# Kernel tuning notes

Measured on AMD Instinct MI355X. Metric: run time of the kernel, lower is better.

## Reference

```python
import jax, jax.numpy as jnp
from jax import lax
import numpy as np

D_MODEL = 1024
BATCH = 16
SEQ = 256
DEPTH = 2
DEC_BATCH = 4
DEC_SEQ = 1024

F32 = jnp.float32
GRID_W = 64
N_MIXERS = 4
W_GRP = D_MODEL // N_MIXERS
N_HEADS = 4
HEAD_V = W_GRP // N_HEADS
HGRN_DK = HEAD_V
GLA_DK = HEAD_V // 2
GLA_RANK = 16
GLA_NORMALIZER = 16.0
RG_BLOCKS = N_HEADS
RG_BLOCK = W_GRP // RG_BLOCKS
RG_CONV = 4
RG_C = 8.0
SCONV_W = 3
D_FF = 4 * D_MODEL
CHUNK = 32
EPS = 1e-6
F_FLOOR = 1e-20
SPLIT_SIZES = (
    N_HEADS * HGRN_DK, N_HEADS * HEAD_V, N_HEADS * HGRN_DK, N_HEADS * HGRN_DK, W_GRP,
    N_HEADS * GLA_DK, N_HEADS * GLA_DK, W_GRP, W_GRP, GLA_RANK, GLA_RANK,
    W_GRP, W_GRP,
    W_GRP, W_GRP, W_GRP,
)
PROJ_W = sum(SPLIT_SIZES)


def rmsnorm(x, g):
    xf = x.astype(F32)
    y = xf * lax.rsqrt(jnp.mean(xf * xf, axis=-1, keepdims=True) + EPS)
    return (y * g.astype(F32)).astype(x.dtype)


def to_heads(t):
    b, l, _ = t.shape
    return t.reshape(b, l, N_HEADS, -1).transpose(0, 2, 1, 3)


def head_norm_gate(o, g, gain):
    b, h, l, dv = o.shape
    o = o.transpose(0, 2, 1, 3)
    o = o * lax.rsqrt(jnp.mean(o * o, axis=-1, keepdims=True) + EPS)
    o = o.reshape(b, l, h * dv) * gain.astype(F32)
    return (o * jax.nn.silu(g.astype(F32))).astype(g.dtype)


def chunk_gla(q, k, v, log_a, s0):
    b, h, l, dk = q.shape
    dv = v.shape[-1]
    n = l // CHUNK
    q = q.reshape(b, h, n, CHUNK, dk)
    k = k.reshape(b, h, n, CHUNK, dk)
    v = v.reshape(b, h, n, CHUNK, dv)
    cum = jnp.cumsum(log_a.reshape(b, h, n, CHUNK, dk), axis=3)
    last = cum[:, :, :, -1:, :]
    causal = jnp.tril(jnp.ones((CHUNK, CHUNK), dtype=bool))[:, :, None]
    diff = cum[:, :, :, :, None, :] - cum[:, :, :, None, :, :]
    decay = jnp.where(causal, jnp.exp(jnp.minimum(diff, 0.0)), 0.0)
    scores = jnp.einsum('bhntd,bhnsd,bhntsd->bhnts', q, k, decay)
    o_intra = jnp.einsum('bhnts,bhnse->bhnte', scores, v)
    ds = jnp.einsum('bhncd,bhnce->bhnde', k * jnp.exp(last - cum), v)
    a_chunk = jnp.exp(last[:, :, :, 0, :])

    def step(s, inp):
        a_n, ds_n = inp
        return a_n[..., None] * s + ds_n, s

    s_final, s_in = lax.scan(step, s0, (jnp.moveaxis(a_chunk, 2, 0), jnp.moveaxis(ds, 2, 0)))
    s_in = jnp.moveaxis(s_in, 0, 2)
    o_inter = jnp.einsum('bhntd,bhnde->bhnte', q * jnp.exp(cum), s_in)
    return (o_intra + o_inter).reshape(b, h, l, dv), s_final


def bidirectional_gla(q, v, ks, log_as, s0):
    outs, finals = [], []
    for d in range(2):
        qd, kd, vd, ad = q, ks[d], v, log_as[d]
        if d == 1:
            qd, kd, vd, ad = (jnp.flip(t, axis=2) for t in (qd, kd, vd, ad))
        o, sf = chunk_gla(qd, kd, vd, ad, s0[:, d].astype(F32))
        outs.append(jnp.flip(o, axis=2) if d == 1 else o)
        finals.append(sf)
    return outs[0] + outs[1], jnp.stack(finals, axis=1)


def hgrn2_mixer(q, i, f_fwd, f_bwd, g, lb, norm_g, s0):
    qh = to_heads(q.astype(F32))
    vh = to_heads(i.astype(F32))
    lb = lb.astype(F32)
    ks, las = [], []
    for d, fl in enumerate((f_fwd, f_bwd)):
        f = lb[d] + (1.0 - lb[d]) * jax.nn.sigmoid(fl.astype(F32))
        log_f = jnp.log(jnp.maximum(f, F_FLOOR))
        ks.append(to_heads(1.0 - f))
        las.append(to_heads(log_f))
    o, sf = bidirectional_gla(qh, vh, ks, las, s0)
    return head_norm_gate(o, g, norm_g), sf


def gla_mixer(q, k, v, g, a_fwd, a_bwd, wa2, ba2, norm_g, s0):
    qh = to_heads(q.astype(F32)) * (GLA_DK ** -0.5)
    kh = to_heads(k.astype(F32))
    vh = to_heads(v.astype(F32))
    las = [to_heads(jax.nn.log_sigmoid((a @ wa2[d] + ba2[d]).astype(F32)) / GLA_NORMALIZER)
           for d, a in enumerate((a_fwd, a_bwd))]
    o, sf = bidirectional_gla(qh, vh, [kh, kh], las, s0)
    return head_norm_gate(o, g, norm_g), sf


def causal_conv(u, w, bias):
    l = u.shape[1]
    kw = w.shape[0]
    up = jnp.pad(u, ((0, 0), (kw - 1, 0), (0, 0)))
    out = bias
    for j in range(kw):
        out = out + up[:, j:j + l] * w[j]
    return out


def block_diag(x, w, bias):
    b, l, _ = x.shape
    y = jnp.einsum('blnc,ncd->blnd', x.reshape(b, l, RG_BLOCKS, RG_BLOCK), w.astype(F32))
    return y.reshape(b, l, W_GRP) + bias.astype(F32)


def rglru_scan(x, r, ig, lam, h0):
    log_a = -RG_C * r * jax.nn.softplus(-lam)
    a = jnp.exp(log_a)
    bx = jnp.sqrt(-jnp.expm1(2.0 * log_a)) * (ig * x)
    bx = bx.at[:, 0].add(a[:, 0] * h0)

    def combine(e1, e2):
        a1, b1 = e1
        a2, b2 = e2
        return a1 * a2, a2 * b1 + b2

    _, h = lax.associative_scan(combine, (a, bx), axis=1)
    return h, h[:, -1]


def rglru_mixer(u, gate, conv_w, conv_b, w_r, b_r, w_i, b_i, lam, h0):
    u = u.astype(F32)
    outs, finals = [], []
    for d in range(2):
        ud = jnp.flip(u, axis=1) if d == 1 else u
        xc = causal_conv(ud, conv_w[d].astype(F32), conv_b[d].astype(F32))
        r = jax.nn.sigmoid(block_diag(xc, w_r[d], b_r[d]))
        ig = jax.nn.sigmoid(block_diag(xc, w_i[d], b_i[d]))
        h, hf = rglru_scan(xc, r, ig, lam[d].astype(F32), h0[:, d].astype(F32))
        outs.append(jnp.flip(h, axis=1) if d == 1 else h)
        finals.append(hf)
    y = (outs[0] + outs[1]) * jax.nn.gelu(gate.astype(F32))
    return y.astype(gate.dtype), jnp.stack(finals, axis=1)


def short_conv_mixer(bg, cg, v, w, rows):
    u = cg * v
    b, l, ch = u.shape
    u = u.reshape(b, rows, l // rows, ch)
    pad = SCONV_W // 2
    up = jnp.pad(u, ((0, 0), (0, 0), (pad, pad), (0, 0)))
    seg = l // rows
    y = up[:, :, 0:seg] * w[0]
    for j in range(1, SCONV_W):
        y = y + up[:, :, j:j + seg] * w[j]
    return bg * y.reshape(b, l, ch)


def trunk_layer(x, mod, rows, s_hgrn, s_gla, s_rg, lb, norm1_g, norm2_g, w_in, w_out,
                hgrn_norm_g, gla_wa2, gla_ba2, gla_norm_g, rg_conv_w, rg_conv_b,
                rg_w_r, rg_b_r, rg_w_i, rg_b_i, rg_lambda, sconv_w, mlp_w1, mlp_w2):
    shift1, scale1, gate1, shift2, scale2, gate2 = jnp.split(mod[:, None, :], 6, axis=-1)
    h = rmsnorm(x, norm1_g) * (1 + scale1) + shift1
    proj = h @ w_in
    points = np.cumsum(SPLIT_SIZES)[:-1].tolist()
    (a_q, a_i, a_ff, a_fb, a_g, b_q, b_k, b_v, b_g, b_af, b_ab,
     c_x, c_g, d_b, d_c, d_v) = jnp.split(proj, points, axis=-1)
    o_a, sf_a = hgrn2_mixer(a_q, a_i, a_ff, a_fb, a_g, lb, hgrn_norm_g, s_hgrn)
    o_b, sf_b = gla_mixer(b_q, b_k, b_v, b_g, b_af, b_ab, gla_wa2, gla_ba2, gla_norm_g, s_gla)
    o_c, sf_c = rglru_mixer(c_x, c_g, rg_conv_w, rg_conv_b, rg_w_r, rg_b_r, rg_w_i, rg_b_i,
                            rg_lambda, s_rg)
    o_d = short_conv_mixer(d_b, d_c, d_v, sconv_w, rows)
    mix = jnp.concatenate([o_a, o_b, o_c, o_d], axis=-1) @ w_out
    x = x + gate1 * mix
    h2 = rmsnorm(x, norm2_g) * (1 + scale2) + shift2
    ff = jnp.square(jax.nn.relu(h2 @ mlp_w1)) @ mlp_w2
    x = x + gate2 * ff
    return x, sf_a, sf_b, sf_c


def setup_inputs(seed: int = 0) -> dict:
    key = jax.random.key(seed)
    ks = jax.random.split(key, 32)
    D = D_MODEL

    def nrm(k, shape, s):
        return jax.random.normal(k, shape, F32) * s

    def gain(k, shape):
        return 1.0 + 0.1 * jax.random.normal(k, shape, F32)

    u = jax.random.uniform(ks[29], (DEPTH, 2, W_GRP), F32, 0.9, 0.999)
    p_a = u ** (1.0 / RG_C)
    rg_lambda = jnp.log(p_a) - jnp.log1p(-p_a)
    return {
        'x_prompt': nrm(ks[0], (BATCH, SEQ, D), 1.0),
        'x_sample': nrm(ks[1], (DEC_BATCH, DEC_SEQ, D), 1.0),
        'state_hgrn': nrm(ks[2], (DEC_BATCH, DEPTH, 2, N_HEADS, HGRN_DK, HEAD_V), 0.5),
        'state_gla': nrm(ks[3], (DEC_BATCH, DEPTH, 2, N_HEADS, GLA_DK, HEAD_V), 0.5),
        'state_rglru': nrm(ks[4], (DEC_BATCH, DEPTH, 2, W_GRP), 0.5),
        'c': nrm(ks[5], (DEC_BATCH, D), 1.0),
        'c_ctx': nrm(ks[6], (D,), 1.0),
        'norm1_g': gain(ks[7], (DEPTH, D)),
        'norm2_g': gain(ks[8], (DEPTH, D)),
        'ada_w': nrm(ks[9], (DEPTH, D, 6 * D), 0.3 * D ** -0.5),
        'ada_b': nrm(ks[10], (DEPTH, 6 * D), 0.02),
        'w_in': nrm(ks[11], (DEPTH, D, PROJ_W), D ** -0.5),
        'w_out': nrm(ks[12], (DEPTH, D, D), D ** -0.5),
        'hgrn_lb_logits': nrm(ks[13], (DEPTH, 2, W_GRP), 1.0),
        'hgrn_norm_g': gain(ks[14], (DEPTH, W_GRP)),
        'gla_wa2': nrm(ks[15], (DEPTH, 2, GLA_RANK, N_HEADS * GLA_DK), GLA_RANK ** -0.5),
        'gla_ba2': nrm(ks[16], (DEPTH, 2, N_HEADS * GLA_DK), 0.1),
        'gla_norm_g': gain(ks[17], (DEPTH, W_GRP)),
        'rg_conv_w': nrm(ks[18], (DEPTH, 2, RG_CONV, W_GRP), RG_CONV ** -0.5),
        'rg_conv_b': nrm(ks[19], (DEPTH, 2, W_GRP), 0.02),
        'rg_w_r': nrm(ks[20], (DEPTH, 2, RG_BLOCKS, RG_BLOCK, RG_BLOCK), RG_BLOCK ** -0.5),
        'rg_b_r': nrm(ks[21], (DEPTH, 2, W_GRP), 0.02),
        'rg_w_i': nrm(ks[22], (DEPTH, 2, RG_BLOCKS, RG_BLOCK, RG_BLOCK), RG_BLOCK ** -0.5),
        'rg_b_i': nrm(ks[23], (DEPTH, 2, W_GRP), 0.02),
        'rg_lambda': rg_lambda,
        'sconv_w': nrm(ks[24], (DEPTH, SCONV_W, W_GRP), SCONV_W ** -0.5),
        'mlp_w1': nrm(ks[25], (DEPTH, D, D_FF), D ** -0.5),
        'mlp_w2': nrm(ks[26], (DEPTH, D_FF, D), D_FF ** -0.5),
        'final_norm_g': gain(ks[27], (D,)),
    }


def reference(x_prompt, x_sample, state_hgrn, state_gla, state_rglru, c, c_ctx,
              norm1_g, norm2_g, ada_w, ada_b, w_in, w_out, hgrn_lb_logits, hgrn_norm_g,
              gla_wa2, gla_ba2, gla_norm_g, rg_conv_w, rg_conv_b, rg_w_r, rg_b_r,
              rg_w_i, rg_b_i, rg_lambda, sconv_w, mlp_w1, mlp_w2, final_norm_g):
    sm = jax.nn.softmax(hgrn_lb_logits.astype(F32), axis=0)
    lower_bounds = jnp.cumsum(sm, axis=0) - sm[0]
    b_ctx = x_prompt.shape[0]
    rows = x_sample.shape[1] // GRID_W
    zero_h = jnp.zeros((b_ctx, 2, N_HEADS, HGRN_DK, HEAD_V), F32)
    zero_g = jnp.zeros((b_ctx, 2, N_HEADS, GLA_DK, HEAD_V), F32)
    zero_r = jnp.zeros((b_ctx, 2, W_GRP), F32)
    xp, xs = x_prompt, x_sample
    new_h, new_g, new_r = [], [], []
    for l in range(DEPTH):
        lw = (norm1_g[l], norm2_g[l], w_in[l], w_out[l], hgrn_norm_g[l], gla_wa2[l], gla_ba2[l],
              gla_norm_g[l], rg_conv_w[l], rg_conv_b[l], rg_w_r[l], rg_b_r[l], rg_w_i[l],
# ... rest of the reference not shown
```

## Files before the change

### kernel.hip

```cpp
#include <hip/hip_runtime.h>
#include <hip/hip_cooperative_groups.h>
#include <cstdio>
#include <cstdint>
namespace cg = cooperative_groups;

#ifndef MEGA
#define MEGA 1
#endif
#ifndef REPEAT_MASK
#define REPEAT_MASK 0u
#endif

#define DI __device__ __forceinline__
#define LAS __attribute__((address_space(3)))
typedef unsigned short bf16_t;
typedef short bf16x8 __attribute__((ext_vector_type(8)));
typedef float f32x4 __attribute__((ext_vector_type(4)));
typedef float f32x16 __attribute__((ext_vector_type(16)));
typedef unsigned u32x4 __attribute__((ext_vector_type(4)));
typedef unsigned u32x2 __attribute__((ext_vector_type(2)));
typedef __bf16 bf16x2_t __attribute__((ext_vector_type(2)));
typedef float f32x2_t __attribute__((ext_vector_type(2)));

constexpr int NTOK = 8192, DM = 1024, NP = 3584, DFF = 4096;
constexpr int A_Q = 0, A_I = 256, A_FF = 512, A_FB = 768, A_G = 1024, B_Q = 1280, B_K = 1408, B_V = 1536, B_G = 1792, B_AF = 2048, B_AB = 2064,
              C_X = 2080, C_G = 2336, D_B = 2592, D_C = 2848, D_V = 3104, PW = 3360;
constexpr size_t MiB = 1u << 20;
constexpr size_t WS_WIN = 0, WS_WOUT = 14 * MiB, WS_W1 = 18 * MiB, WS_W2 = 34 * MiB, WS_MOD = 50 * MiB, WS_HM = 51 * MiB, WS_BIG = 67 * MiB,
                 WS_OI = 131 * MiB, WS_DSA = 147 * MiB, WS_DSB = 179 * MiB, WS_QHA = 195 * MiB, WS_QHB = 203 * MiB, WS_HL = 207 * MiB, WS_CP = 223 * MiB,
                 WS_ACHA = 239 * MiB, WS_ACHB = 239 * MiB + 512 * 1024, WS_RAGA = 240 * MiB, WS_RAGH = 240 * MiB + 512 * 1024, WS_BAR = 241 * MiB, WS_END = 242 * MiB;
constexpr int OUT_SH = 8388608, OUT_SG = OUT_SH + 1048576, OUT_SR = OUT_SG + 524288;
constexpr int LDS_BYTES = 147456;

struct Params { const float* in[29]; float* out; unsigned char* ws; size_t zo; int ph_lo, ph_hi;
    DI const float* IN(int i) const { return in[i] + zo; } };

DI float bf2f(bf16_t u) { return __uint_as_float(((unsigned)u) << 16); }
DI unsigned pk2(float lo, float hi) { f32x2_t v = {lo, hi}; bf16x2_t b = __builtin_convertvector(v, bf16x2_t); return __builtin_bit_cast(unsigned, b); }
DI bf16_t f2bf(float x) { return (bf16_t)(pk2(x, 0.f) & 0xffffu); }
DI bf16x8 pack8(const float* v) { u32x4 p; p.x = pk2(v[0], v[1]); p.y = pk2(v[2], v[3]); p.z = pk2(v[4], v[5]); p.w = pk2(v[6], v[7]); return __builtin_bit_cast(bf16x8, p); }
// ... 251 lines not shown
    float* mod = (float*)(p.ws + WS_MOD);
    LAS float* st = (LAS float*)lds + wid * 640;
    LAS float* red = (LAS float*)(lds + 32768);
    for (int bu = bid; bu < 192; bu += G) {
        const int l = bu / 96, cgp = bu % 96, col = cgp * 64 + lane;
        for (int i = lane; i < 640; i += 64) { const int row = i / 128, k = wid * 128 + (i % 128); const float cv = row == 0 ? c_ctx[k] : c[(row - 1) * 1024 + k]; st[i] = siluf_(cv); }
        __syncthreads();
        float acc[5] = {0.f, 0.f, 0.f, 0.f, 0.f};
        const float* W = ada_w + (size_t)l * 1024 * 6144 + (size_t)(wid * 128) * 6144 + col;
#pragma unroll 16
        for (int kk = 0; kk < 128; ++kk) { const float w = W[(size_t)kk * 6144];
#pragma unroll
            for (int row = 0; row < 5; ++row) acc[row] += st[row * 128 + kk] * w; }
#pragma unroll
        for (int row = 0; row < 5; ++row) red[(wid * 5 + row) * 64 + lane] = acc[row];
        __syncthreads();
        if (tid < 320) { const int row = tid / 64, ln = tid % 64; float s = 0.f;
#pragma unroll
            for (int w = 0; w < 8; ++w) s += red[(w * 5 + row) * 64 + ln];
            const int cc = cgp * 64 + ln; mod[(l * 5 + row) * 6144 + cc] = s + ada_b[l * 6144 + cc]; }
        __syncthreads();
    }
    const int gw = bid * 8 + wid, GW = G * 8;
    LAS unsigned char* scr = lds + 65536 + wid * 9216;
    for (int u = gw; u < 6400; u += GW) {
        const int l = u / 3200; int r = u % 3200;
        if (r < 896) transpose_unit(p.IN(11) + (size_t)l * 1024 * PW, 1024, PW, NP, (bf16_t*)(p.ws + WS_WIN) + (size_t)l * NP * 1024, r, lane, scr);
        else if (r < 1152) transpose_unit(p.IN(12) + (size_t)l * 1024 * 1024, 1024, 1024, 1024, (bf16_t*)(p.ws + WS_WOUT) + (size_t)l * 1024 * 1024, r - 896, lane, scr);
        else if (r < 2176) transpose_unit(p.IN(26) + (size_t)l * 1024 * 4096, 1024, 4096, 4096, (bf16_t*)(p.ws + WS_W1) + (size_t)l * 4096 * 1024, r - 1152, lane, scr);
        else transpose_unit(p.IN(27) + (size_t)l * 4096 * 1024, 4096, 1024, 1024, (bf16_t*)(p.ws + WS_W2) + (size_t)l * 1024 * 4096, r - 2176, lane, scr);
    }
}

DI void phase_norm(const Params& p, int l, int which, const int tid) {
    const int lane = tid & 63, wid = tid >> 6, gw = blockIdx.x * 8 + wid, GW = gridDim.x * 8;
    const float* mod = (const float*)(p.ws + WS_MOD);
    bf16_t* hm = (bf16_t*)(p.ws + WS_HM);
    const float* g = which == 0 ? p.IN(7) + l * 1024 : (which == 1 ? p.IN(8) + l * 1024 : p.IN(28));
    const bool first = (which == 0 && l == 0), from_in = (l == 0 && which != 2);
    for (int row0 = gw; row0 < NTOK; row0 += 4 * GW) {
        f32x4 v[4][4]; float ss[4];
#pragma unroll
        for (int k = 0; k < 4; ++k) {
            const int row = row0 + k * GW; ss[k] = 0.f;
            if (row < NTOK) {
                const float* xr = from_in ? (row < 4096 ? p.IN(0) + (size_t)row * 1024 : p.IN(1) + (size_t)(row - 4096) * 1024) : p.out + (size_t)row * 1024;
#pragma unroll
                for (int j = 0; j < 4; ++j) v[k][j] = ((const f32x4*)xr)[lane + 64 * j];
                if (!first) {
                    const bf16_t* pr = (const bf16_t*)(p.ws + WS_DSA) + (size_t)row * 1024;
#pragma unroll
                    for (int j = 0; j < 4; ++j) { const u32x2 pp = ((const u32x2*)pr)[lane + 64 * j], pq = ((const u32x2*)(pr + (size_t)NTOK * 1024))[lane + 64 * j];
                        v[k][j].x += __uint_as_float(pp.x << 16) + __uint_as_float(pq.x << 16); v[k][j].y += __uint_as_float(pp.x & 0xffff0000u) + __uint_as_float(pq.x & 0xffff0000u);
                        v[k][j].z += __uint_as_float(pp.y << 16) + __uint_as_float(pq.y << 16); v[k][j].w += __uint_as_float(pp.y & 0xffff0000u) + __uint_as_float(pq.y & 0xffff0000u); }
                }
            }
        }
#pragma unroll
        for (int k = 0; k < 4; ++k) {
            const int row = row0 + k * GW;
            if (row < NTOK) {
#pragma unroll
                for (int j = 0; j < 4; ++j) ss[k] += (v[k][j].x * v[k][j].x + v[k][j].y * v[k][j].y) + (v[k][j].z * v[k][j].z + v[k][j].w * v[k][j].w);
            }
        }
#pragma unroll
        for (int o = 1; o < 64; o <<= 1) {
#pragma unroll
            for (int k = 0; k < 4; ++k) ss[k] += shx(ss[k], lane, o);
        }
#pragma unroll
        for (int k = 0; k < 4; ++k) {
            const int row = row0 + k * GW;
            if (row < NTOK) {
                const float rstd = rsqrtf(ss[k] * (1.f / 1024.f) + 1e-6f);
                if (which == 2) {
                    float* yo = p.out + (size_t)row * 1024;
#pragma unroll
                    for (int j = 0; j < 4; ++j) { const f32x4 gv = ((const f32x4*)g)[lane + 64 * j]; ((f32x4*)yo)[lane + 64 * j] = v[k][j] * rstd * gv; }
                } else {
                    const float* mr = mod + (size_t)(l * 5 + modrow_of(row)) * 6144 + (which == 0 ? 0 : 3072);
#pragma unroll
                    for (int j = 0; j < 4; ++j) { const f32x4 gv = ((const f32x4*)g)[lane + 64 * j]; const f32x4 sh = ((const f32x4*)mr)[lane + 64 * j], sc = ((const f32x4*)(mr + 1024))[lane + 64 * j];
                        const f32x4 hv = v[k][j] * rstd * gv * (sc + 1.f) + sh;
                        u32x2 o; o.x = pk2(hv.x, hv.y); o.y = pk2(hv.z, hv.w);
                        ((u32x2*)(hm + (size_t)row * 1024))[lane + 64 * j] = o;
                        if (!first) ((f32x4*)(p.out + (size_t)row * 1024))[lane + 64 * j] = v[k][j]; }
                }
            }
        }
    }
}

constexpr int M1_TILE_BYTES = 66048, M1_WL_BYTES = 9216;
template <int NCOL8, int NROWS>
DI void stage_tile(const char* proj, LAS unsigned char* tile, int row_first, int col0, int pitchB, int dstB, int s0, int s1, int tid) {
    constexpr int NCH = NCOL8 * NROWS, IT = (NCH + 511) / 512;
    u32x4 v[IT];
#pragma unroll
    for (int i = 0; i < IT; ++i) { const int id = tid + 512 * i; const int row = id / NCOL8, cc = id % NCOL8, t = row_first + row;
        v[i] = (u32x4){0u, 0u, 0u, 0u};
        if (id < NCH && t >= s0 && t < s1) v[i] = *(const u32x4*)(proj + ((size_t)t * NP + col0 + cc * 8) * 2); }
#pragma unroll
    for (int i = 0; i < IT; ++i) { const int id = tid + 512 * i; const int row = id / NCOL8, cc = id % NCOL8;
        if (id < NCH) *(LAS u32x4*)(tile + row * pitchB + dstB + cc * 16) = v[i]; }
}

template <int MIX>
DI void m1_gla_wave(const Params& p, int l, int c, int hd, int dir, const LAS unsigned char* tile, LAS unsigned char* wl, const LAS unsigned char* wlp, int lane) {
    constexpr int DK = MIX == 0 ? 64 : 32, NT = DK / 32, PITCH = DK + 8, TP = MIX == 0 ? 1032 : 552;
    const int r = lane & 31, hh = lane >> 5, tok0 = c * 32;
    const LAS bf16_t* T = (const LAS bf16_t*)tile;
    LAS bf16_t* Qt = (LAS bf16_t*)wl; LAS bf16_t* Kt = Qt + 32 * PITCH;
    char* DS = (char*)(p.ws + (MIX == 0 ? WS_DSA : WS_DSB));
    float* ACH = (float*)(p.ws + (MIX == 0 ? WS_ACHA : WS_ACHB));
    char* QH = (char*)(p.ws + (MIX == 0 ? WS_QHA : WS_QHB));
    float* OI = (float*)(p.ws + WS_OI);
    const int tba = 4 * hh * TP, tb = tba + r;
#define TROW(li) ((8 * ((li) >> 2) + ((li) & 3)) * TP)
    const int vcol = MIX == 0 ? 256 + hd * 64 : 256 + hd * 64;
// ... 152 lines not shown
#pragma unroll
        for (int li = 0; li < 16; ++li) {
            const int tr = lbase + sgn * (8 * (li >> 2) + 4 * hh + (li & 3)) + 3;
            float xcv = cbv;
#pragma unroll
            for (int tap = 0; tap < 4; ++tap) xcv += cwv[tap] * bf2f(T[(tr + sgn * (tap - 3)) * TP + ch]);
            const float rv = sigmoidf_(rr[li] + brv), iv = sigmoidf_(ri[li] + biv);
            const float loga = c8 * rv;
            a[li] = __expf(loga); bx[li] = __builtin_amdgcn_sqrtf(om_exp(2.f * loga)) * iv * xcv;
        }
        float Ag[4], Bg[4], pA[4], pB[4];
#pragma unroll
        for (int g = 0; g < 4; ++g) { float hl = 0.f, ap = 1.f;
#pragma unroll
            for (int i = 0; i < 4; ++i) { hl = a[4 * g + i] * hl + bx[4 * g + i]; ap *= a[4 * g + i]; }
            Ag[g] = ap; Bg[g] = hl; pA[g] = shx(ap, lane, 32); pB[g] = shx(hl, lane, 32); }
        float Hrun = 0.f, Prun = 1.f;
        const bool first = (hh == 0);
#pragma unroll
        for (int g = 0; g < 4; ++g) {
            const float A0 = first ? Ag[g] : pA[g], B0 = first ? Bg[g] : pB[g];
            const float A1 = first ? pA[g] : Ag[g], B1 = first ? pB[g] : Bg[g];
            float hcur = first ? Hrun : (A0 * Hrun + B0), pcur = first ? Prun : Prun * A0;
            Hrun = A1 * (A0 * Hrun + B0) + B1; Prun = Prun * A0 * A1;
#pragma unroll
            for (int i = 0; i < 4; ++i) { hcur = a[4 * g + i] * hcur + bx[4 * g + i]; pcur *= a[4 * g + i];
                const int tg = tok0 + lbase + sgn * (8 * g + 4 * hh + i);
                HL[((size_t)dir * NTOK + tg) * 256 + ch] = hcur; CP[((size_t)dir * NTOK + tg) * 256 + ch] = pcur; }
        }
        if (hh == 0) { RAGA[(c * 2 + dir) * 256 + ch] = Prun; RAGH[(c * 2 + dir) * 256 + ch] = Hrun; }
    }
}

DI void phase_m1(const Params& p, int l, LAS unsigned char* lds, const int tid) {
    const int lane = tid & 63, wid = __builtin_amdgcn_readfirstlane(tid >> 6);
    const char* proj = (const char*)(p.ws + WS_BIG);
    LAS unsigned char* tile = lds;
    LAS unsigned char* wl = lds + M1_TILE_BYTES + wid * M1_WL_BYTES;
    LAS unsigned char* wlp = lds + M1_TILE_BYTES + (wid ^ 1) * M1_WL_BYTES;
    for (int c = blockIdx.x; c < 256; c += gridDim.x) {
        int ln = lane, td = tid; asm volatile("" : "+v"(ln), "+v"(td));
        const int tok0 = c * 32;
        int s0, s1;
        if (c < 128) { s0 = (c >> 3) * 256; s1 = s0 + 256; } else { s0 = 4096 + ((c - 128) >> 5) * 1024; s1 = s0 + 1024; }
        stage_tile<128, 32>(proj, tile, tok0, 0, 2064, 0, 0, NTOK, td);
        __syncthreads();
        m1_gla_wave<0>(p, l, c, wid >> 1, wid & 1, tile, wl, wlp, ln);
        __builtin_amdgcn_sched_barrier(0); asm volatile("" : "+v"(ln), "+v"(td));
        stage_tile<64, 32>(proj, tile, tok0, B_Q, 1104, 0, 0, NTOK, td);
        stage_tile<4, 32>(proj, tile, tok0, B_AF, 1104, 1024, 0, NTOK, td);
        __syncthreads();
        m1_gla_wave<1>(p, l, c, wid >> 1, wid & 1, tile, wl, wlp, ln);
        __builtin_amdgcn_sched_barrier(0); asm volatile("" : "+v"(ln), "+v"(td));
        stage_tile<32, 38>(proj, tile, tok0 - 3, C_X, 528, 0, s0, s1, td);
        __syncthreads();
        m1_rg_wave(p, l, c, wid >> 1, wid & 1, tile, ln);
        __syncthreads();
    }
}

DI void m2_chain8(const Params& p, int l, int id) {
    const int sq = id / 6144; int rem = id % 6144;
    const int hd = rem / 1536, dir = (rem / 768) & 1; int f = rem % 768;
    const int mix = f < 512 ? 0 : 1; if (mix) f -= 512;
    const int dk = mix == 0 ? 64 : 32, S_ = dk / 16;
    const int lane_ = f & 63, ns = f >> 6, n = ns / S_, s = ns % S_;
    const int d0 = 16 * s + 8 * (lane_ >> 5), e = 32 * n + (lane_ & 31);
    char* DS = (char*)(p.ws + (mix == 0 ? WS_DSA : WS_DSB));
    const float* ACH = (const float*)(p.ws + (mix == 0 ? WS_ACHA : WS_ACHB));
    float zf = 0.f; asm volatile("" : "+v"(zf));
    float S[8];
#pragma unroll
    for (int j = 0; j < 8; ++j) S[j] = zf;
    int c0, N;
    if (sq < 16) { c0 = sq * 8; N = 8; }
    else { c0 = 128 + (sq - 16) * 32; N = 32; const int b = sq - 16;
        const float* s0p = mix == 0 ? p.IN(2) + (size_t)((((b * 2 + l) * 2 + dir) * 4 + hd)) * 4096 : p.IN(3) + (size_t)((((b * 2 + l) * 2 + dir) * 4 + hd)) * 2048;
#pragma unroll
        for (int j = 0; j < 8; ++j) S[j] = s0p[(d0 + j) * 64 + e]; }
    for (int n0 = 0; n0 < N; n0 += 8) {
        u32x4 v[8]; f32x4 a0[8], a1[8];
#pragma unroll
        for (int i = 0; i < 8; ++i) { const int nn = n0 + i, c = c0 + (dir == 0 ? nn : N - 1 - nn); const size_t ui = (size_t)((c * 4 + hd) * 2 + dir);
            v[i] = *(const u32x4*)(DS + ui * (dk * 128) + f * 16); a0[i] = *(const f32x4*)(ACH + ui * dk + d0); a1[i] = *(const f32x4*)(ACH + ui * dk + d0 + 4); }
#pragma unroll
        for (int i = 0; i < 8; ++i) { const int nn = n0 + i, c = c0 + (dir == 0 ? nn : N - 1 - nn); const size_t ui = (size_t)((c * 4 + hd) * 2 + dir);
            u32x4 o; o.x = pk2(S[0], S[1]); o.y = pk2(S[2], S[3]); o.z = pk2(S[4], S[5]); o.w = pk2(S[6], S[7]);
            *(u32x4*)(DS + ui * (dk * 128) + f * 16) = o;
            S[0] = a0[i].x * S[0] + __uint_as_float(v[i].x << 16); S[1] = a0[i].y * S[1] + __uint_as_float(v[i].x & 0xffff0000u);
            S[2] = a0[i].z * S[2] + __uint_as_float(v[i].y << 16); S[3] = a0[i].w * S[3] + __uint_as_float(v[i].y & 0xffff0000u);
            S[4] = a1[i].x * S[4] + __uint_as_float(v[i].z << 16); S[5] = a1[i].y * S[5] + __uint_as_float(v[i].z & 0xffff0000u);
            S[6] = a1[i].z * S[6] + __uint_as_float(v[i].w << 16); S[7] = a1[i].w * S[7] + __uint_as_float(v[i].w & 0xffff0000u); }
    }
    if (sq < 16) { const int b = sq;
        float* op = mix == 0 ? p.out + OUT_SH + (size_t)((((b * 2 + l) * 2 + dir) * 4 + hd)) * 4096 : p.out + OUT_SG + (size_t)((((b * 2 + l) * 2 + dir) * 4 + hd)) * 2048;
#pragma unroll
        for (int j = 0; j < 8; ++j) op[(d0 + j) * 64 + e] = S[j]; }
}
DI void phase_m2(const Params& p, int l, const int tid) {
    const int gt = blockIdx.x * 512 + tid, GT = gridDim.x * 512;
    for (int id = gt; id < 20 * 6144; id += GT) m2_chain8(p, l, 20 * 6144 - 1 - id);
    float* RAGH = (float*)(p.ws + WS_RAGH); const float* RAGA = (const float*)(p.ws + WS_RAGA);
    for (int id = GT - 1 - gt; id < 20 * 512; id += GT) {
        const int sq = id / 512, dir = (id >> 8) & 1, ch = id & 255;
        int c0, N; float h = 0.f;
        if (sq < 16) { c0 = sq * 8; N = 8; } else { c0 = 128 + (sq - 16) * 32; N = 32; h = p.IN(4)[((size_t)((sq - 16) * 2 + l) * 2 + dir) * 256 + ch]; }
        for (int n0 = 0; n0 < N; n0 += 8) {
            float v[8], av[8];
#pragma unroll
            for (int i = 0; i < 8; ++i) { const int n = n0 + i, c = c0 + (dir == 0 ? n : N - 1 - n); v[i] = RAGH[(c * 2 + dir) * 256 + ch]; av[i] = RAGA[(c * 2 + dir) * 256 + ch]; }
#pragma unroll
            for (int i = 0; i < 8; ++i) { const int n = n0 + i, c = c0 + (dir == 0 ? n : N - 1 - n); RAGH[(c * 2 + dir) * 256 + ch] = h; h = av[i] * h + v[i]; }
        }
        if (sq < 16) p.out[OUT_SR + ((size_t)(sq * 2 + l) * 2 + dir) * 256 + ch] = h;
    }
}

template <int MIX>
DI void m3_gla_unit(const Params& p, int l, int c, int hd, int lane) {
    constexpr int DK = MIX == 0 ? 64 : 32;
    const int r = lane & 31, hh = lane >> 5, tok0 = c * 32;
    const bf16_t* proj = (const bf16_t*)(p.ws + WS_BIG);
    const bf16_t* DS = (const bf16_t*)(p.ws + (MIX == 0 ? WS_DSA : WS_DSB));
    const bf16_t* QH = (const bf16_t*)(p.ws + (MIX == 0 ? WS_QHA : WS_QHB));
    const float* oi = (const float*)(p.ws + WS_OI) + (size_t)((MIX * 256 + c) * 4 + hd) * 2048;
    bf16_t* mix = (bf16_t*)(p.ws + WS_HM);
    f32x16 acc[2];
#pragma unroll
    for (int n = 0; n < 2; ++n)
#pragma unroll
        for (int g = 0; g < 4; ++g) { const f32x4 v = *(const f32x4*)(oi + ((n * 4 + g) * 64 + lane) * 4); acc[n][4 * g] = v.x; acc[n][4 * g + 1] = v.y; acc[n][4 * g + 2] = v.z; acc[n][4 * g + 3] = v.w; }
#pragma unroll
    for (int dir = 0; dir < 2; ++dir) {
        const bf16_t* sp = DS + (size_t)((c * 4 + hd) * 2 + dir) * (DK * 64);
#pragma unroll
        for (int s = 0; s < DK / 16; ++s) {
            const bf16x8 qf = MIX == 0 ? *(const bf16x8*)(QH + (size_t)(tok0 + r) * 512 + dir * 256 + hd * 64 + 16 * s + 8 * hh)
                                       : *(const bf16x8*)(QH + (size_t)(tok0 + r) * 256 + dir * 128 + hd * 32 + 16 * s + 8 * hh);
#pragma unroll
            for (int n = 0; n < 2; ++n) {
                const bf16x8 sf = *(const bf16x8*)(sp + ((n * (DK / 16) + s) * 64 + lane) * 8);
                acc[n] = MFMA32(sf, qf, acc[n]);
            }
        }
    }
    float ss = 0.f;
#pragma unroll
// ... 1 lines not shown
#pragma unroll
        for (int i = 0; i < 16; ++i) ss += acc[n][i] * acc[n][i];
    ss += shx(ss, lane, 32);
    const float rstd = rsqrtf(ss * (1.f / 64.f) + 1e-6f);
    const float* gain = (MIX == 0 ? p.IN(14) : p.IN(17)) + l * 256 + hd * 64;
    const bf16_t* grow = proj + (size_t)(tok0 + r) * NP + (MIX == 0 ? A_G : B_G) + hd * 64;
    bf16_t* orow = mix + (size_t)(tok0 + r) * 1024 + MIX * 256 + hd * 64;
#pragma unroll
    for (int n = 0; n < 2; ++n)
#pragma unroll
        for (int g = 0; g < 4; ++g) {
            const int e = 32 * n + 8 * g + 4 * hh;
            const u32x2 gg = *(const u32x2*)(grow + e); const f32x4 gn = *(const f32x4*)(gain + e);
            const float g0 = __uint_as_float(gg.x << 16), g1 = __uint_as_float(gg.x & 0xffff0000u), g2 = __uint_as_float(gg.y << 16), g3 = __uint_as_float(gg.y & 0xffff0000u);
            u32x2 o; o.x = pk2(acc[n][4 * g] * rstd * gn.x * siluf_(g0), acc[n][4 * g + 1] * rstd * gn.y * siluf_(g1));
            o.y = pk2(acc[n][4 * g + 2] * rstd * gn.z * siluf_(g2), acc[n][4 * g + 3] * rstd * gn.w * siluf_(g3));
            *(u32x2*)(orow + e) = o;
        }
}

DI float gelu_tanh(float x) { const float u = 0.7978845608028654f * (x + 0.044715f * x * x * x); const float t = 1.f - 2.f * rcpf_(__expf(2.f * u) + 1.f); return 0.5f * x * (1.f + t); }

DI void phase_m3(const Params& p, int l, const int tid) {
    const int lane = tid & 63, wid = __builtin_amdgcn_readfirstlane(tid >> 6), gw = blockIdx.x * 8 + wid, GW = gridDim.x * 8;
    for (int u = gw; u < 2048; u += GW) {
        const int ty = u & 1, idx = u >> 1, c = idx >> 2, hd = idx & 3;
        int ln = lane; asm volatile("" : "+v"(ln));
        if (ty == 0) m3_gla_unit<0>(p, l, c, hd, ln); else m3_gla_unit<1>(p, l, c, hd, ln);
    }
    const int gt = blockIdx.x * 512 + tid, GT = gridDim.x * 512;
    const bf16_t* proj = (const bf16_t*)(p.ws + WS_BIG);
    bf16_t* mix = (bf16_t*)(p.ws + WS_HM);
    const float* HL = (const float*)(p.ws + WS_HL); const float* CP = (const float*)(p.ws + WS_CP); const float* HIN = (const float*)(p.ws + WS_RAGH);
    for (int id = gt; id < NTOK * 64; id += GT) {
        const int tok = id >> 6, ch = (id & 63) * 4, c = tok >> 5;
        const f32x4 hf = *(const f32x4*)(HL + (size_t)tok * 256 + ch), hb = *(const f32x4*)(HL + ((size_t)NTOK + tok) * 256 + ch);
        const f32x4 cf = *(const f32x4*)(CP + (size_t)tok * 256 + ch), cb = *(const f32x4*)(CP + ((size_t)NTOK + tok) * 256 + ch);
        const f32x4 inf_ = *(const f32x4*)(HIN + (c * 2 + 0) * 256 + ch), inb = *(const f32x4*)(HIN + (c * 2 + 1) * 256 + ch);
        const u32x2 gg = *(const u32x2*)(proj + (size_t)tok * NP + C_G + ch);
        const f32x4 y = hf + cf * inf_ + hb + cb * inb;
        u32x2 o; o.x = pk2(y.x * gelu_tanh(__uint_as_float(gg.x << 16)), y.y * gelu_tanh(__uint_as_float(gg.x & 0xffff0000u)));
        o.y = pk2(y.z * gelu_tanh(__uint_as_float(gg.y << 16)), y.w * gelu_tanh(__uint_as_float(gg.y & 0xffff0000u)));
        *(u32x2*)(mix + (size_t)tok * 1024 + 512 + ch) = o;
    }
    const float* sw = p.IN(25) + l * 3 * 256;
    for (int id = gt; id < NTOK * 64; id += GT) {
        const int tok = id >> 6, ch = (id & 63) * 4;
        const int seg = tok < 4096 ? 256 : 64, pos = tok & (seg - 1);
        f32x4 y = {0.f, 0.f, 0.f, 0.f};
#pragma unroll
        for (int j = 0; j < 3; ++j) {
            const int pp = pos + j - 1;
            if (pp >= 0 && pp < seg) {
                const int tt = tok + j - 1;
                const u32x2 cc = *(const u32x2*)(proj + (size_t)tt * NP + D_C + ch), vv = *(const u32x2*)(proj + (size_t)tt * NP + D_V + ch);
                const f32x4 w = *(const f32x4*)(sw + j * 256 + ch);
                y.x += w.x * __uint_as_float(cc.x << 16) * __uint_as_float(vv.x << 16); y.y += w.y * __uint_as_float(cc.x & 0xffff0000u) * __uint_as_float(vv.x & 0xffff0000u);
                y.z += w.z * __uint_as_float(cc.y << 16) * __uint_as_float(vv.y << 16); y.w += w.w * __uint_as_float(cc.y & 0xffff0000u) * __uint_as_float(vv.y & 0xffff0000u);
            }
        }
        const u32x2 bb = *(const u32x2*)(proj + (size_t)tok * NP + D_B + ch);
        u32x2 o; o.x = pk2(y.x * __uint_as_float(bb.x << 16), y.y * __uint_as_float(bb.x & 0xffff0000u));
        o.y = pk2(y.z * __uint_as_float(bb.y << 16), y.w * __uint_as_float(bb.y & 0xffff0000u));
        *(u32x2*)(mix + (size_t)tok * 1024 + 768 + ch) = o;
    }
}

__global__ void __launch_bounds__(512, 2) fwd_kernel(Params pin) {
    extern __shared__ __attribute__((aligned(16))) unsigned char lds_raw[];
    LAS unsigned char* lds = (LAS unsigned char*)lds_raw;
    cg::grid_group grid = cg::this_grid();
    const int G = gridDim.x, bid = blockIdx.x;
    volatile LAS unsigned* bst = (volatile LAS unsigned*)(lds + LDS_BYTES - 16);
    if (threadIdx.x < 4) bst[threadIdx.x] = 0u;
    __syncthreads();
    const XcdBarrier xbar = xcd_barrier_post((unsigned*)(pin.ws + WS_BAR), bst);
    int nsync = 0;
    for (int ph2 = 2 * pin.ph_lo; ph2 < 2 * pin.ph_hi; ++ph2) {
        const int ph = ph2 >> 1;
        if ((ph2 & 1) && !((REPEAT_MASK >> ph) & 1u)) continue;
        size_t zo = 0; asm volatile("" : "+s"(zo));
        int tid = threadIdx.x; asm volatile("" : "+v"(tid));
        Params p = pin; p.ws += zo; p.out += zo; p.zo = zo;
        const float* mod = (const float*)(p.ws + WS_MOD);
        bf16_t* hm = (bf16_t*)(p.ws + WS_HM); bf16_t* big = (bf16_t*)(p.ws + WS_BIG);
        if (ph == 0) phase_p0(p, lds, tid);
        else if (ph == 19) phase_norm(p, 0, 2, tid);
        else {
            const int l = (ph - 1) / 9, s = (ph - 1) % 9;
            pg8::StaticOrder S;
            if (s == 0) phase_norm(p, l, 0, tid);
            else if (s == 1) { pg8::Gemm g{hm, (const bf16_t*)(p.ws + WS_WIN) + (size_t)l * NP * 1024, NTOK, NP, 1024, 1024}; S.init(NTOK, NP, G, bid);
                pg8::EpiBf16<0> E{big, NP}; pg8::gemm_phase(lds, g, S, E, tid); }
            else if (s == 2) phase_m1(p, l, lds, tid);
            else if (s == 3) phase_m2(p, l, tid);
            else if (s == 4) phase_m3(p, l, tid);
            else if (s == 5) { pg8::Gemm g{hm, (const bf16_t*)(p.ws + WS_WOUT) + (size_t)l * 1024 * 1024, NTOK, 1024, 512, 1024}; S.init(NTOK, 1024, G, bid, 2);
                pg8::EpiResid E{mod + (size_t)l * 5 * 6144 + 2048, (bf16_t*)(p.ws + WS_DSA)}; pg8::gemm_phase(lds, g, S, E, tid); }
            else if (s == 6) phase_norm(p, l, 1, tid);
            else if (s == 7) { pg8::Gemm g{hm, (const bf16_t*)(p.ws + WS_W1) + (size_t)l * 4096 * 1024, NTOK, DFF, 1024, 1024}; S.init(NTOK, DFF, G, bid);
                pg8::EpiBf16<1> E{big, DFF}; pg8::gemm_phase(lds, g, S, E, tid); }
            else { pg8::Gemm g{big, (const bf16_t*)(p.ws + WS_W2) + (size_t)l * 1024 * 4096, NTOK, 1024, 2048, DFF}; S.init(NTOK, 1024, G, bid, 2);
                pg8::EpiResid E{mod + (size_t)l * 5 * 6144 + 5120, (bf16_t*)(p.ws + WS_DSA)}; pg8::gemm_phase(lds, g, S, E, tid); }
        }
        if (ph2 + 2 < 2 * pin.ph_hi || (!(ph2 & 1) && ((REPEAT_MASK >> ph) & 1u))) { if (nsync == 0) grid.sync(); else xcd_barrier(xbar); ++nsync; }
    }
}

extern "C" void kernel_launch(void* const* d_in, const int* in_sizes, int n_in, void* d_out, int out_size, void* d_ws, size_t ws_size, hipStream_t stream) {
    static int grid = 0;
    if (grid == 0) {
        if (n_in != 29 || ws_size < WS_END) { fprintf(stderr, "kernel_launch: unexpected n_in %d / ws %zu\n", n_in, ws_size); grid = -1; return; }
        int dev = 0, cus = 0, per_cu = 0;
        hipGetDevice(&dev); hipDeviceGetAttribute(&cus, hipDeviceAttributeMultiprocessorCount, dev);
        if (hipFuncSetAttribute((const void*)fwd_kernel, hipFuncAttributeMaxDynamicSharedMemorySize, LDS_BYTES) != hipSuccess) { fprintf(stderr, "kernel_launch: hipFuncSetAttribute failed\n"); grid = -1; return; }
        if (hipOccupancyMaxActiveBlocksPerMultiprocessor(&per_cu, (const void*)fwd_kernel, 512, LDS_BYTES) != hipSuccess || per_cu < 1) { fprintf(stderr, "kernel_launch: occupancy query says %d\n", per_cu); per_cu = 1; }
        (void)hipGetLastError();
        grid = cus * 1;
        if (grid <= 0) grid = 256;
    }
    if (grid < 0) return;
    if (hipMemsetAsync((char*)d_ws + WS_BAR, 0, 16384, stream) != hipSuccess) { fprintf(stderr, "kernel_launch: memset failed\n"); return; }
    Params p{};
    for (int i = 0; i < 29; ++i) p.in[i] = (const float*)d_in[i];
    p.out = (float*)d_out; p.ws = (unsigned char*)d_ws;
#if MEGA
    p.ph_lo = 0; p.ph_hi = 20;
    void* args[] = {&p};
    hipError_t e = hipLaunchCooperativeKernel((const void*)fwd_kernel, dim3(grid), dim3(512), args, LDS_BYTES, stream);
    if (e != hipSuccess) fprintf(stderr, "cooperative launch failed: %s (grid %d)\n", hipGetErrorString(e), grid);
#else
    for (int ph = 0; ph < 20; ++ph) { p.ph_lo = ph; p.ph_hi = ph + 1; hipLaunchKernelGGL(fwd_kernel, dim3(grid), dim3(512), LDS_BYTES, stream, p); }
#endif
}
```

Before: 894.0 us.

## Drop barrier memset, batch loads in m3 loops, add dry-run probe paths

Removes the host-side hipMemsetAsync of the barrier area. Block 0 now zeroes the barrier words inside the kernel, and the XCD barrier is initialised after the first grid.sync, which saves a separate launch before the cooperative kernel. The two elementwise loops in phase_m3 now issue four iterations' loads before computing, giving more memory-level parallelism. It also adds dry-run variants of norm/m1/m2/resid phases for odd ph2 iterations that write to scratch; these only run when REPEAT_MASK is set, so they are a timing probe.

Measured after the change: 877.7 us. About the same (-1.8%).

```diff
diff --git a/kernel.hip b/kernel.hip
--- a/kernel.hip
+++ b/kernel.hip
@@ -6,6 +6,9 @@
 
 #ifndef MEGA
 #define MEGA 1
+#endif
+#ifndef M1_PROBE_STAGES
+#define M1_PROBE_STAGES 7
 #endif
 #ifndef REPEAT_MASK
 #define REPEAT_MASK 0u
@@ -323,10 +326,11 @@
     }
 }
 
-DI void phase_norm(const Params& p, int l, int which, const int tid) {
+DI void phase_norm(const Params& p, int l, int which, const int tid, const bool dry = false) {
     const int lane = tid & 63, wid = tid >> 6, gw = blockIdx.x * 8 + wid, GW = gridDim.x * 8;
     const float* mod = (const float*)(p.ws + WS_MOD);
-    bf16_t* hm = (bf16_t*)(p.ws + WS_HM);
+    bf16_t* hm = (bf16_t*)(p.ws + (dry ? WS_OI : WS_HM));
+    float* xo = dry ? (float*)(p.ws + WS_HL) : p.out;
     const float* g = which == 0 ? p.IN(7) + l * 1024 : (which == 1 ? p.IN(8) + l * 1024 : p.IN(28));
     const bool first = (which == 0 && l == 0), from_in = (l == 0 && which != 2);
     for (int row0 = gw; row0 < NTOK; row0 += 4 * GW) {
@@ -366,7 +370,7 @@
             if (row < NTOK) {
                 const float rstd = rsqrtf(ss[k] * (1.f / 1024.f) + 1e-6f);
                 if (which == 2) {
-                    float* yo = p.out + (size_t)row * 1024;
+                    float* yo = xo + (size_t)row * 1024;
 #pragma unroll
                     for (int j = 0; j < 4; ++j) { const f32x4 gv = ((const f32x4*)g)[lane + 64 * j]; ((f32x4*)yo)[lane + 64 * j] = v[k][j] * rstd * gv; }
                 } else {
@@ -376,7 +380,7 @@
                         const f32x4 hv = v[k][j] * rstd * gv * (sc + 1.f) + sh;
                         u32x2 o; o.x = pk2(hv.x, hv.y); o.y = pk2(hv.z, hv.w);
                         ((u32x2*)(hm + (size_t)row * 1024))[lane + 64 * j] = o;
-                        if (!first) ((f32x4*)(p.out + (size_t)row * 1024))[lane + 64 * j] = v[k][j]; }
+                        if (!first) ((f32x4*)(xo + (size_t)row * 1024))[lane + 64 * j] = v[k][j]; }
                 }
             }
         }
@@ -595,7 +599,7 @@
     }
 }
 
-DI void phase_m1(const Params& p, int l, LAS unsigned char* lds, const int tid) {
+DI void phase_m1(const Params& p, int l, LAS unsigned char* lds, const int tid, const int stages = 7) {
     const int lane = tid & 63, wid = __builtin_amdgcn_readfirstlane(tid >> 6);
     const char* proj = (const char*)(p.ws + WS_BIG);
     LAS unsigned char* tile = lds;
@@ -606,23 +610,29 @@
         const int tok0 = c * 32;
         int s0, s1;
         if (c < 128) { s0 = (c >> 3) * 256; s1 = s0 + 256; } else { s0 = 4096 + ((c - 128) >> 5) * 1024; s1 = s0 + 1024; }
+        if (stages & 1) {
         stage_tile<128, 32>(proj, tile, tok0, 0, 2064, 0, 0, NTOK, td);
         __syncthreads();
         m1_gla_wave<0>(p, l, c, wid >> 1, wid & 1, tile, wl, wlp, ln);
         __builtin_amdgcn_sched_barrier(0); asm volatile("" : "+v"(ln), "+v"(td));
+        }
+        if (stages & 2) {
         stage_tile<64, 32>(proj, tile, tok0, B_Q, 1104, 0, 0, NTOK, td);
         stage_tile<4, 32>(proj, tile, tok0, B_AF, 1104, 1024, 0, NTOK, td);
         __syncthreads();
         m1_gla_wave<1>(p, l, c, wid >> 1, wid & 1, tile, wl, wlp, ln);
         __builtin_amdgcn_sched_barrier(0); asm volatile("" : "+v"(ln), "+v"(td));
+        }
+        if (stages & 4) {
         stage_tile<32, 38>(proj, tile, tok0 - 3, C_X, 528, 0, s0, s1, td);
         __syncthreads();
         m1_rg_wave(p, l, c, wid >> 1, wid & 1, tile, ln);
         __syncthreads();
-    }
-}
-
-DI void m2_chain8(const Params& p, int l, int id) {
+        }
+    }
+}
+
+DI void m2_chain8(const Params& p, int l, int id, const bool dry) {
     const int sq = id / 6144; int rem = id % 6144;
     const int hd = rem / 1536, dir = (rem / 768) & 1; int f = rem % 768;
     const int mix = f < 512 ? 0 : 1; if (mix) f -= 512;
@@ -630,6 +640,7 @@
     const int lane_ = f & 63, ns = f >> 6, n = ns / S_, s = ns % S_;
     const int d0 = 16 * s + 8 * (lane_ >> 5), e = 32 * n + (lane_ & 31);
     char* DS = (char*)(p.ws + (mix == 0 ? WS_DSA : WS_DSB));
+    char* DSO = dry ? (char*)(p.ws + (mix == 0 ? WS_HM : WS_BIG + 56 * MiB)) : DS;
     const float* ACH = (const float*)(p.ws + (mix == 0 ? WS_ACHA : WS_ACHB));
     float zf = 0.f; asm volatile("" : "+v"(zf));
     float S[8];
@@ -649,21 +660,23 @@
 #pragma unroll
         for (int i = 0; i < 8; ++i) { const int nn = n0 + i, c = c0 + (dir == 0 ? nn : N - 1 - nn); const size_t ui = (size_t)((c * 4 + hd) * 2 + dir);
             u32x4 o; o.x = pk2(S[0], S[1]); o.y = pk2(S[2], S[3]); o.z = pk2(S[4], S[5]); o.w = pk2(S[6], S[7]);
-            *(u32x4*)(DS + ui * (dk * 128) + f * 16) = o;
+            *(u32x4*)(DSO + ui * (dk * 128) + f * 16) = o;
             S[0] = a0[i].x * S[0] + __uint_as_float(v[i].x << 16); S[1] = a0[i].y * S[1] + __uint_as_float(v[i].x & 0xffff0000u);
             S[2] = a0[i].z * S[2] + __uint_as_float(v[i].y << 16); S[3] = a0[i].w * S[3] + __uint_as_float(v[i].y & 0xffff0000u);
             S[4] = a1[i].x * S[4] + __uint_as_float(v[i].z << 16); S[5] = a1[i].y * S[5] + __uint_as_float(v[i].z & 0xffff0000u);
             S[6] = a1[i].z * S[6] + __uint_as_float(v[i].w << 16); S[7] = a1[i].w * S[7] + __uint_as_float(v[i].w & 0xffff0000u); }
     }
     if (sq < 16) { const int b = sq;
-        float* op = mix == 0 ? p.out + OUT_SH + (size_t)((((b * 2 + l) * 2 + dir) * 4 + hd)) * 4096 : p.out + OUT_SG + (size_t)((((b * 2 + l) * 2 + dir) * 4 + hd)) * 2048;
+        float* ob = dry ? (float*)(p.ws + 243 * MiB) - OUT_SH : p.out;
+        float* op = mix == 0 ? ob + OUT_SH + (size_t)((((b * 2 + l) * 2 + dir) * 4 + hd)) * 4096 : ob + OUT_SG + (size_t)((((b * 2 + l) * 2 + dir) * 4 + hd)) * 2048;
 #pragma unroll
         for (int j = 0; j < 8; ++j) op[(d0 + j) * 64 + e] = S[j]; }
 }
-DI void phase_m2(const Params& p, int l, const int tid) {
+DI void phase_m2(const Params& p, int l, const int tid, const bool dry = false) {
     const int gt = blockIdx.x * 512 + tid, GT = gridDim.x * 512;
-    for (int id = gt; id < 20 * 6144; id += GT) m2_chain8(p, l, 20 * 6144 - 1 - id);
+    for (int id = gt; id < 20 * 6144; id += GT) m2_chain8(p, l, 20 * 6144 - 1 - id, dry);
     float* RAGH = (float*)(p.ws + WS_RAGH); const float* RAGA = (const float*)(p.ws + WS_RAGA);
+    float* RAGO = dry ? (float*)(p.ws + 250 * MiB) : RAGH; float* SRO = dry ? (float*)(p.ws + 251 * MiB) - OUT_SR : p.out;
     for (int id = GT - 1 - gt; id < 20 * 512; id += GT) {
         const int sq = id / 512, dir = (id >> 8) & 1, ch = id & 255;
         int c0, N; float h = 0.f;
@@ -673,9 +686,9 @@
 #pragma unroll
             for (int i = 0; i < 8; ++i) { const int n = n0 + i, c = c0 + (dir == 0 ? n : N - 1 - n); v[i] = RAGH[(c * 2 + dir) * 256 + ch]; av[i] = RAGA[(c * 2 + dir) * 256 + ch]; }
 #pragma unroll
-            for (int i = 0; i < 8; ++i) { const int n = n0 + i, c = c0 + (dir == 0 ? n : N - 1 - n); RAGH[(c * 2 + dir) * 256 + ch] = h; h = av[i] * h + v[i]; }
-        }
-        if (sq < 16) p.out[OUT_SR + ((size_t)(sq * 2 + l) * 2 + dir) * 256 + ch] = h;
+            for (int i = 0; i < 8; ++i) { const int n = n0 + i, c = c0 + (dir == 0 ? n : N - 1 - n); RAGO[(c * 2 + dir) * 256 + ch] = h; h = av[i] * h + v[i]; }
+        }
+        if (sq < 16) SRO[OUT_SR + ((size_t)(sq * 2 + l) * 2 + dir) * 256 + ch] = h;
     }
 }
 
@@ -743,37 +756,41 @@
     const bf16_t* proj = (const bf16_t*)(p.ws + WS_BIG);
     bf16_t* mix = (bf16_t*)(p.ws + WS_HM);
     const float* HL = (const float*)(p.ws + WS_HL); const float* CP = (const float*)(p.ws + WS_CP); const float* HIN = (const float*)(p.ws + WS_RAGH);
-    for (int id = gt; id < NTOK * 64; id += GT) {
-        const int tok = id >> 6, ch = (id & 63) * 4, c = tok >> 5;
-        const f32x4 hf = *(const f32x4*)(HL + (size_t)tok * 256 + ch), hb = *(const f32x4*)(HL + ((size_t)NTOK + tok) * 256 + ch);
-        const f32x4 cf = *(const f32x4*)(CP + (size_t)tok * 256 + ch), cb = *(const f32x4*)(CP + ((size_t)NTOK + tok) * 256 + ch);
-        const f32x4 inf_ = *(const f32x4*)(HIN + (c * 2 + 0) * 256 + ch), inb = *(const f32x4*)(HIN + (c * 2 + 1) * 256 + ch);
-        const u32x2 gg = *(const u32x2*)(proj + (size_t)tok * NP + C_G + ch);
-        const f32x4 y = hf + cf * inf_ + hb + cb * inb;
-        u32x2 o; o.x = pk2(y.x * gelu_tanh(__uint_as_float(gg.x << 16)), y.y * gelu_tanh(__uint_as_float(gg.x & 0xffff0000u)));
-        o.y = pk2(y.z * gelu_tanh(__uint_as_float(gg.y << 16)), y.w * gelu_tanh(__uint_as_float(gg.y & 0xffff0000u)));
-        *(u32x2*)(mix + (size_t)tok * 1024 + 512 + ch) = o;
+    for (int id0 = gt; id0 < NTOK * 64; id0 += 4 * GT) {
+        f32x4 hf[4], hb[4], cf[4], cb[4], inf_[4], inb[4]; u32x2 gg[4];
+#pragma unroll
+        for (int k = 0; k < 4; ++k) { const int id = id0 + k * GT; if (id < NTOK * 64) { const int tok = id >> 6, ch = (id & 63) * 4, c = tok >> 5;
+            hf[k] = *(const f32x4*)(HL + (size_t)tok * 256 + ch); hb[k] = *(const f32x4*)(HL + ((size_t)NTOK + tok) * 256 + ch);
+            cf[k] = *(const f32x4*)(CP + (size_t)tok * 256 + ch); cb[k] = *(const f32x4*)(CP + ((size_t)NTOK + tok) * 256 + ch);
+            inf_[k] = *(const f32x4*)(HIN + (c * 2 + 0) * 256 + ch); inb[k] = *(const f32x4*)(HIN + (c * 2 + 1) * 256 + ch);
+            gg[k] = *(const u32x2*)(proj + (size_t)tok * NP + C_G + ch); } }
+#pragma unroll
+        for (int k = 0; k < 4; ++k) { const int id = id0 + k * GT; if (id < NTOK * 64) { const int tok = id >> 6, ch = (id & 63) * 4;
+            const f32x4 y = hf[k] + cf[k] * inf_[k] + hb[k] + cb[k] * inb[k];
+            u32x2 o; o.x = pk2(y.x * gelu_tanh(__uint_as_float(gg[k].x << 16)), y.y * gelu_tanh(__uint_as_float(gg[k].x & 0xffff0000u)));
+            o.y = pk2(y.z * gelu_tanh(__uint_as_float(gg[k].y << 16)), y.w * gelu_tanh(__uint_as_float(gg[k].y & 0xffff0000u)));
+            *(u32x2*)(mix + (size_t)tok * 1024 + 512 + ch) = o; } }
     }
     const float* sw = p.IN(25) + l * 3 * 256;
-    for (int id = gt; id < NTOK * 64; id += GT) {
-        const int tok = id >> 6, ch = (id & 63) * 4;
-        const int seg = tok < 4096 ? 256 : 64, pos = tok & (seg - 1);
-        f32x4 y = {0.f, 0.f, 0.f, 0.f};
-#pragma unroll
-        for (int j = 0; j < 3; ++j) {
-            const int pp = pos + j - 1;
-            if (pp >= 0 && pp < seg) {
-                const int tt = tok + j - 1;
-                const u32x2 cc = *(const u32x2*)(proj + (size_t)tt * NP + D_C + ch), vv = *(const u32x2*)(proj + (size_t)tt * NP + D_V + ch);
-                const f32x4 w = *(const f32x4*)(sw + j * 256 + ch);
-                y.x += w.x * __uint_as_float(cc.x << 16) * __uint_as_float(vv.x << 16); y.y += w.y * __uint_as_float(cc.x & 0xffff0000u) * __uint_as_float(vv.x & 0xffff0000u);
-                y.z += w.z * __uint_as_float(cc.y << 16) * __uint_as_float(vv.y << 16); y.w += w.w * __uint_as_float(cc.y & 0xffff0000u) * __uint_as_float(vv.y & 0xffff0000u);
-            }
-        }
-        const u32x2 bb = *(const u32x2*)(proj + (size_t)tok * NP + D_B + ch);
-        u32x2 o; o.x = pk2(y.x * __uint_as_float(bb.x << 16), y.y * __uint_as_float(bb.x & 0xffff0000u));
-        o.y = pk2(y.z * __uint_as_float(bb.y << 16), y.w * __uint_as_float(bb.y & 0xffff0000u));
-        *(u32x2*)(mix + (size_t)tok * 1024 + 768 + ch) = o;
+    for (int id0 = gt; id0 < NTOK * 64; id0 += 4 * GT) {
+        u32x2 cc[4][3], vv[4][3], bb[4];
+#pragma unroll
+        for (int k = 0; k < 4; ++k) { const int id = id0 + k * GT; if (id < NTOK * 64) { const int tok = id >> 6, ch = (id & 63) * 4;
+            const int seg = tok < 4096 ? 256 : 64, pos = tok & (seg - 1);
+#pragma unroll
+            for (int j = 0; j < 3; ++j) { const int pp = pos + j - 1; cc[k][j] = (u32x2){0u, 0u}; vv[k][j] = (u32x2){0u, 0u};
+                if (pp >= 0 && pp < seg) { const int tt = tok + j - 1; cc[k][j] = *(const u32x2*)(proj + (size_t)tt * NP + D_C + ch); vv[k][j] = *(const u32x2*)(proj + (size_t)tt * NP + D_V + ch); } }
+            bb[k] = *(const u32x2*)(proj + (size_t)tok * NP + D_B + ch); } }
+#pragma unroll
+        for (int k = 0; k < 4; ++k) { const int id = id0 + k * GT; if (id < NTOK * 64) { const int tok = id >> 6, ch = (id & 63) * 4;
+            f32x4 y = {0.f, 0.f, 0.f, 0.f};
+#pragma unroll
+            for (int j = 0; j < 3; ++j) { const f32x4 w = *(const f32x4*)(sw + j * 256 + ch);
+                y.x += w.x * __uint_as_float(cc[k][j].x << 16) * __uint_as_float(vv[k][j].x << 16); y.y += w.y * __uint_as_float(cc[k][j].x & 0xffff0000u) * __uint_as_float(vv[k][j].x & 0xffff0000u);
+                y.z += w.z * __uint_as_float(cc[k][j].y << 16) * __uint_as_float(vv[k][j].y << 16); y.w += w.w * __uint_as_float(cc[k][j].y & 0xffff0000u) * __uint_as_float(vv[k][j].y & 0xffff0000u); }
+            u32x2 o; o.x = pk2(y.x * __uint_as_float(bb[k].x << 16), y.y * __uint_as_float(bb[k].x & 0xffff0000u));
+            o.y = pk2(y.z * __uint_as_float(bb[k].y << 16), y.w * __uint_as_float(bb[k].y & 0xffff0000u));
+            *(u32x2*)(mix + (size_t)tok * 1024 + 768 + ch) = o; } }
     }
 }
 
@@ -785,7 +802,8 @@
     volatile LAS unsigned* bst = (volatile LAS unsigned*)(lds + LDS_BYTES - 16);
     if (threadIdx.x < 4) bst[threadIdx.x] = 0u;
     __syncthreads();
-    const XcdBarrier xbar = xcd_barrier_post((unsigned*)(pin.ws + WS_BAR), bst);
+    if (bid == 0 && pin.ph_lo == 0) { unsigned* bw = (unsigned*)(pin.ws + WS_BAR); for (int i = threadIdx.x; i < 4096; i += 512) bw[i] = 0u; }
+    XcdBarrier xbar; xbar.bar = (unsigned*)(pin.ws + WS_BAR); xbar.x = 0; xbar.st = bst;
     int nsync = 0;
     for (int ph2 = 2 * pin.ph_lo; ph2 < 2 * pin.ph_hi; ++ph2) {
         const int ph = ph2 >> 1;
@@ -796,25 +814,25 @@
         const float* mod = (const float*)(p.ws + WS_MOD);
         bf16_t* hm = (bf16_t*)(p.ws + WS_HM); bf16_t* big = (bf16_t*)(p.ws + WS_BIG);
         if (ph == 0) phase_p0(p, lds, tid);
-        else if (ph == 19) phase_norm(p, 0, 2, tid);
+        else if (ph == 19) phase_norm(p, 0, 2, tid, (ph2 & 1) != 0);
         else {
             const int l = (ph - 1) / 9, s = (ph - 1) % 9;
             pg8::StaticOrder S;
-            if (s == 0) phase_norm(p, l, 0, tid);
+            if (s == 0) phase_norm(p, l, 0, tid, (ph2 & 1) != 0);
             else if (s == 1) { pg8::Gemm g{hm, (const bf16_t*)(p.ws + WS_WIN) + (size_t)l * NP * 1024, NTOK, NP, 1024, 1024}; S.init(NTOK, NP, G, bid);
                 pg8::EpiBf16<0> E{big, NP}; pg8::gemm_phase(lds, g, S, E, tid); }
-            else if (s == 2) phase_m1(p, l, lds, tid);
-            else if (s == 3) phase_m2(p, l, tid);
+            else if (s == 2) phase_m1(p, l, lds, tid, (ph2 & 1) ? M1_PROBE_STAGES : 7);
+            else if (s == 3) phase_m2(p, l, tid, (ph2 & 1) != 0);
             else if (s == 4) phase_m3(p, l, tid);
             else if (s == 5) { pg8::Gemm g{hm, (const bf16_t*)(p.ws + WS_WOUT) + (size_t)l * 1024 * 1024, NTOK, 1024, 512, 1024}; S.init(NTOK, 1024, G, bid, 2);
-                pg8::EpiResid E{mod + (size_t)l * 5 * 6144 + 2048, (bf16_t*)(p.ws + WS_DSA)}; pg8::gemm_phase(lds, g, S, E, tid); }
-            else if (s == 6) phase_norm(p, l, 1, tid);
+                pg8::EpiResid E{mod + (size_t)l * 5 * 6144 + 2048, (bf16_t*)(p.ws + ((ph2 & 1) ? WS_HL : WS_DSA))}; pg8::gemm_phase(lds, g, S, E, tid); }
+            else if (s == 6) phase_norm(p, l, 1, tid, (ph2 & 1) != 0);
             else if (s == 7) { pg8::Gemm g{hm, (const bf16_t*)(p.ws + WS_W1) + (size_t)l * 4096 * 1024, NTOK, DFF, 1024, 1024}; S.init(NTOK, DFF, G, bid);
                 pg8::EpiBf16<1> E{big, DFF}; pg8::gemm_phase(lds, g, S, E, tid); }
             else { pg8::Gemm g{big, (const bf16_t*)(p.ws + WS_W2) + (size_t)l * 1024 * 4096, NTOK, 1024, 2048, DFF}; S.init(NTOK, 1024, G, bid, 2);
-                pg8::EpiResid E{mod + (size_t)l * 5 * 6144 + 5120, (bf16_t*)(p.ws + WS_DSA)}; pg8::gemm_phase(lds, g, S, E, tid); }
-        }
-        if (ph2 + 2 < 2 * pin.ph_hi || (!(ph2 & 1) && ((REPEAT_MASK >> ph) & 1u))) { if (nsync == 0) grid.sync(); else xcd_barrier(xbar); ++nsync; }
+                pg8::EpiResid E{mod + (size_t)l * 5 * 6144 + 5120, (bf16_t*)(p.ws + ((ph2 & 1) ? WS_HL : WS_DSA))}; pg8::gemm_phase(lds, g, S, E, tid); }
+        }
+        if (ph2 + 2 < 2 * pin.ph_hi || (!(ph2 & 1) && ((REPEAT_MASK >> ph) & 1u))) { if (nsync == 0) { grid.sync(); xbar = xcd_barrier_post((unsigned*)(pin.ws + WS_BAR), bst); } else xcd_barrier(xbar); ++nsync; }
     }
 }
 
@@ -831,7 +849,6 @@
         if (grid <= 0) grid = 256;
     }
     if (grid < 0) return;
-    if (hipMemsetAsync((char*)d_ws + WS_BAR, 0, 16384, stream) != hipSuccess) { fprintf(stderr, "kernel_launch: memset failed\n"); return; }
     Params p{};
     for (int i = 0; i < 29; ++i) p.in[i] = (const float*)d_in[i];
     p.out = (float*)d_out; p.ws = (unsigned char*)d_ws;
```
